# Kernel tuning notes

Hardware: AMD Instinct MI355X
Metric: run time of the kernel (lower is better)

The kernel has to match this reference:

```python
import math
import jax, jax.numpy as jnp
from jax import lax
import numpy as np


D_MODEL = 1024
BATCH = 1
SEQ = 16384
DEPTH = 1
DEC_BATCH = 16
DEC_SEQ = 32
PAST_LEN = 4096

CHUNK = 64
Q_BLOCK = 128
N_MEM = 256
EPS = 1e-6
NEG_INF = -1e30
MLA_HEADS = 8
MLA_Q_RANK = 384
MLA_KV_RANK = 256
MLA_NOPE = 64
MLA_ROPE = 32
MLA_V = 64
MLA_THETA = 10000.0
MLA_SCALE = (MLA_NOPE + MLA_ROPE) ** -0.5
DIFF_HEADS = 8
DIFF_DC = 32
DIFF_V = 2 * DIFF_DC
DIFF_ROT = DIFF_DC // 4
ROPE_THETA = 500000.0
DIFF_SCALE = DIFF_DC ** -0.5
MEM_HEADS = 4
MEM_DH = 128
MEM_SCALE = MEM_DH ** -0.5
D_FF = 4 * D_MODEL
N_BRANCH = 3
DIFF_QK_W = DIFF_HEADS * 2 * DIFF_DC
DIFF_V_W = DIFF_HEADS * DIFF_V
MEM_W = MEM_HEADS * MEM_DH
MLA_O_W = MLA_HEADS * MLA_V
IN_SIZES = (MLA_Q_RANK, MLA_KV_RANK, MLA_ROPE, DIFF_QK_W, DIFF_QK_W, DIFF_V_W, MEM_W)
IN_SPLIT_POINTS = tuple(int(v) for v in np.cumsum(IN_SIZES)[:-1])
IN_WIDTH = int(sum(IN_SIZES))


def rmsnorm(x, g):
    xf = x.astype(jnp.float32)
    y = xf * lax.rsqrt(jnp.mean(xf * xf, axis=-1, keepdims=True) + EPS)
    return (y * g.astype(jnp.float32)).astype(x.dtype)


def rope(x, pos, rot_dim, theta):
    half = rot_dim // 2
    inv = jnp.power(jnp.float32(theta), -jnp.arange(half, dtype=jnp.float32) * (2.0 / rot_dim))
    ang = pos.astype(jnp.float32)[:, None] * inv[None, :]
    shape = (1, pos.shape[0]) + (1,) * (x.ndim - 3) + (half,)
    c = jnp.cos(ang).reshape(shape)
    s = jnp.sin(ang).reshape(shape)
    xf = x.astype(jnp.float32)
    x1 = xf[..., :half]
    x2 = xf[..., half:rot_dim]
    out = jnp.concatenate([x1 * c - x2 * s, x2 * c + x1 * s, xf[..., rot_dim:]], axis=-1)
    return out.astype(x.dtype)


def sweep_queries(fn, q_args, q_pos):
    t = q_pos.shape[0]
    if t <= Q_BLOCK or t % Q_BLOCK != 0:
        return fn(q_args, q_pos)
    nb = t // Q_BLOCK

    def to_blocks(a):
        return jnp.moveaxis(a.reshape((a.shape[0], nb, Q_BLOCK) + a.shape[2:]), 1, 0)

    def from_blocks(o):
        return jnp.moveaxis(o, 0, 1).reshape((o.shape[1], t) + o.shape[3:])

    blocks = jax.tree_util.tree_map(to_blocks, q_args)
    outs = lax.map(lambda bp: fn(bp[0], bp[1]), (blocks, q_pos.reshape(nb, Q_BLOCK)))
    return jax.tree_util.tree_map(from_blocks, outs)


def memory_kv(mem, norm_g, w_k, w_v):
    b, m, _ = mem.shape
    mn = rmsnorm(mem, norm_g)
    k = jnp.einsum('bmd,de->bme', mn, w_k).reshape(b, m, MEM_HEADS, MEM_DH)
    v = jnp.einsum('bmd,de->bme', mn, w_v).reshape(b, m, MEM_HEADS, MEM_DH)
    return k, v


def layer_forward(x, pos, past, mem_k, mem_v, p, lam_init):
    b, t, _ = x.shape
    f32 = jnp.float32
    xn = rmsnorm(x, p['pre_mix_g'])
    proj = jnp.einsum('btd,de->bte', xn, p['w_in'])
    cq, ckv, kr, dq, dk, dv, mq = jnp.split(proj, IN_SPLIT_POINTS, axis=-1)

    q = jnp.einsum('btr,re->bte', rmsnorm(cq, p['mla_q_norm_g']), p['mla_w_uq'])
    q = q.reshape(b, t, MLA_HEADS, MLA_NOPE + MLA_ROPE)
    q_nope = q[..., :MLA_NOPE]
    q_rope = rope(q[..., MLA_NOPE:], pos, MLA_ROPE, MLA_THETA)
    ckv_new = rmsnorm(ckv, p['mla_kv_norm_g'])
    kr_new = rope(kr[:, :, None, :], pos, MLA_ROPE, MLA_THETA)[:, :, 0, :]

    dq = rope(dq.reshape(b, t, DIFF_HEADS, 2, DIFF_DC), pos, DIFF_ROT, ROPE_THETA)
    dk_new = rope(dk.reshape(b, t, DIFF_HEADS, 2, DIFF_DC), pos, DIFF_ROT, ROPE_THETA)
    dk_new = dk_new.reshape(b, t, DIFF_HEADS, DIFF_V)
    dv_new = dv.reshape(b, t, DIFF_HEADS, DIFF_V)

    mq = mq.reshape(b, t, MEM_HEADS, MEM_DH)

    if past is None:
        ckv_all, kr_all, dk_all, dv_all = ckv_new, kr_new, dk_new, dv_new
    else:
        ckv_all = jnp.concatenate([past[0], ckv_new], axis=1)
        kr_all = jnp.concatenate([past[1], kr_new], axis=1)
        dk_all = jnp.concatenate([past[2], dk_new], axis=1)
        dv_all = jnp.concatenate([past[3], dv_new], axis=1)
    s_len = ckv_all.shape[1]
    k_chunk = jnp.arange(s_len, dtype=jnp.int32) // CHUNK
    k_nope = jnp.einsum('bsr,rhn->bshn', ckv_all, p['mla_w_uk'])
    v_mla = jnp.einsum('bsr,rhv->bshv', ckv_all, p['mla_w_uv'])
    dk_all = dk_all.reshape(b, s_len, DIFF_HEADS, 2, DIFF_DC)
    lam = (jnp.exp(jnp.sum(p['diff_lq1'].astype(f32) * p['diff_lk1'].astype(f32)))
           - jnp.exp(jnp.sum(p['diff_lq2'].astype(f32) * p['diff_lk2'].astype(f32)))
           + lam_init)

    def block(qa, q_pos):
        qn, qr, qd, qm = qa
        mask = k_chunk[None, :] <= (q_pos // CHUNK)[:, None]
        s = (jnp.einsum('bthn,bshn->bhts', qn, k_nope)
             + jnp.einsum('bthe,bse->bhts', qr, kr_all)).astype(f32) * MLA_SCALE
        pm = jax.nn.softmax(jnp.where(mask, s, NEG_INF), axis=-1).astype(v_mla.dtype)
        o_a = jnp.einsum('bhts,bshv->bthv', pm, v_mla)
        sd = jnp.einsum('bthcd,bshcd->bchts', qd, dk_all).astype(f32) * DIFF_SCALE
        pd = jax.nn.softmax(jnp.where(mask, sd, NEG_INF), axis=-1)
        a = (pd[:, 0] - lam * pd[:, 1]).astype(dv_all.dtype)
        o_b = jnp.einsum('bhts,bshv->bthv', a, dv_all)
        sm = jnp.einsum('bthd,bmhd->bhtm', qm, mem_k).astype(f32) * MEM_SCALE
        pmem = jax.nn.softmax(sm, axis=-1).astype(mem_v.dtype)
        o_c = jnp.einsum('bhtm,bmhd->bthd', pmem, mem_v)
        return (o_a, o_b, o_c)

    o_a, o_b, o_c = sweep_queries(block, (q_nope, q_rope, dq, mq), pos)
    o_mla = o_a.reshape(b, t, MLA_O_W)
    o_diff = (rmsnorm(o_b, p['diff_subln_g']) * (1.0 - lam_init)).reshape(b, t, DIFF_V_W)
    o_mem = o_c.reshape(b, t, MEM_W)

    gates = jax.nn.sigmoid(jnp.einsum('btd,de->bte', xn, p['w_gate']) + p['b_gate'])
    gates = gates.reshape(b, t, N_BRANCH, D_MODEL)
    merged = (gates[:, :, 0] * jnp.einsum('bte,ed->btd', o_mla, p['w_o_mla'])
              + gates[:, :, 1] * jnp.einsum('bte,ed->btd', o_diff, p['w_o_diff'])
              + gates[:, :, 2] * jnp.einsum('bte,ed->btd', o_mem, p['w_o_mem']))
    mix = jnp.einsum('btd,de->bte', merged, p['w_out'])
    x = x + rmsnorm(mix, p['post_mix_g'])

    h = rmsnorm(x, p['pre_mlp_g'])
    u = jax.nn.relu(jnp.einsum('btd,df->btf', h, p['w_mlp_up']))
    f = jnp.einsum('btf,fd->btd', u * u, p['w_mlp_down'])
    x = x + rmsnorm(f, p['post_mlp_g'])
    return x, (ckv_new, kr_new, dk_new, dv_new)


def setup_inputs(seed: int = 0) -> dict:
    key = jax.random.key(seed)
    keys = list(jax.random.split(key, 40))

    def nrm(shape, scale=1.0):
        return scale * jax.random.normal(keys.pop(), shape, dtype=jnp.float32)

    def gain(n):
        return 1.0 + 0.05 * nrm((DEPTH, n))

    d = D_MODEL
    return {
        'x_prompt': nrm((BATCH, SEQ, d)),
        'x_sample': nrm((DEC_BATCH, DEC_SEQ, d)),
        'cache_mla_ckv': nrm((DEPTH, DEC_BATCH, PAST_LEN, MLA_KV_RANK)),
        'cache_mla_krope': nrm((DEPTH, DEC_BATCH, PAST_LEN, MLA_ROPE)),
        'cache_diff_k': nrm((DEPTH, DEC_BATCH, PAST_LEN, DIFF_HEADS, DIFF_V)),
        'cache_diff_v': nrm((DEPTH, DEC_BATCH, PAST_LEN, DIFF_HEADS, DIFF_V)),
        'cache_mem_k': nrm((DEPTH, DEC_BATCH, N_MEM, MEM_HEADS, MEM_DH)),
        'cache_mem_v': nrm((DEPTH, DEC_BATCH, N_MEM, MEM_HEADS, MEM_DH)),
        'mem_prompt': nrm((BATCH, N_MEM, d)),
        'pre_mix_g': gain(d),
        'w_in': nrm((DEPTH, d, IN_WIDTH), d ** -0.5),
        'mla_q_norm_g': gain(MLA_Q_RANK),
        'mla_w_uq': nrm((DEPTH, MLA_Q_RANK, MLA_HEADS * (MLA_NOPE + MLA_ROPE)), MLA_Q_RANK ** -0.5),
        'mla_kv_norm_g': gain(MLA_KV_RANK),
        'mla_w_uk': nrm((DEPTH, MLA_KV_RANK, MLA_HEADS, MLA_NOPE), MLA_KV_RANK ** -0.5),
        'mla_w_uv': nrm((DEPTH, MLA_KV_RANK, MLA_HEADS, MLA_V), MLA_KV_RANK ** -0.5),
        'diff_lq1': nrm((DEPTH, DIFF_DC), 0.1),
        'diff_lk1': nrm((DEPTH, DIFF_DC), 0.1),
        'diff_lq2': nrm((DEPTH, DIFF_DC), 0.1),
        'diff_lk2': nrm((DEPTH, DIFF_DC), 0.1),
        'diff_subln_g': gain(DIFF_V),
        'mem_norm_g': gain(d),
        'w_mem_k': nrm((DEPTH, d, MEM_W), d ** -0.5),
        'w_mem_v': nrm((DEPTH, d, MEM_W), d ** -0.5),
        'w_o_mla': nrm((DEPTH, MLA_O_W, d), MLA_O_W ** -0.5),
        'w_o_diff': nrm((DEPTH, DIFF_V_W, d), DIFF_V_W ** -0.5),
        'w_o_mem': nrm((DEPTH, MEM_W, d), MEM_W ** -0.5),
        'w_gate': nrm((DEPTH, d, N_BRANCH * d), d ** -0.5),
        'b_gate': nrm((DEPTH, N_BRANCH * d), 0.01),
        'w_out': nrm((DEPTH, d, d), d ** -0.5),
        'post_mix_g': gain(d),
        'pre_mlp_g': gain(d),
        'w_mlp_up': nrm((DEPTH, d, D_FF), d ** -0.5),
        'w_mlp_down': nrm((DEPTH, D_FF, d), D_FF ** -0.5),
        'post_mlp_g': gain(d),
    }


def reference(x_prompt, x_sample, cache_mla_ckv, cache_mla_krope, cache_diff_k, cache_diff_v,
              cache_mem_k, cache_mem_v, mem_prompt, pre_mix_g, w_in, mla_q_norm_g, mla_w_uq,
              mla_kv_norm_g, mla_w_uk, mla_w_uv, diff_lq1, diff_lk1, diff_lq2, diff_lk2,
              diff_subln_g, mem_norm_g, w_mem_k, w_mem_v, w_o_mla, w_o_diff, w_o_mem, w_gate,
              b_gate, w_out, post_mix_g, pre_mlp_g, w_mlp_up, w_mlp_down, post_mlp_g):
    past_len = cache_mla_ckv.shape[2]
    pos_p = jnp.arange(x_prompt.shape[1], dtype=jnp.int32)
    pos_s = past_len + jnp.arange(x_sample.shape[1], dtype=jnp.int32)
    xp, xs = x_prompt, x_sample
    p_ckv, p_kr, p_dk, p_dv, p_mk, p_mv = [], [], [], [], [], []
    s_ckv, s_kr, s_dk, s_dv = [], [], [], []
    for l in range(DEPTH):
        lam_init = 0.8 - 0.6 * math.exp(-0.3 * l)
        p = {
            'pre_mix_g': pre_mix_g[l], 'w_in': w_in[l],
            'mla_q_norm_g': mla_q_norm_g[l], 'mla_w_uq': mla_w_uq[l],
            'mla_kv_norm_g': mla_kv_norm_g[l], 'mla_w_uk': mla_w_uk[l], 'mla_w_uv': mla_w_uv[l],
            'diff_lq1': diff_lq1[l], 'diff_lk1': diff_lk1[l],
            'diff_lq2': diff_lq2[l], 'diff_lk2': diff_lk2[l], 'diff_subln_g': diff_subln_g[l],
            'w_o_mla': w_o_mla[l], 'w_o_diff': w_o_diff[l], 'w_o_mem': w_o_mem[l],
            'w_gate': w_gate[l], 'b_gate': b_gate[l], 'w_out': w_out[l],
            'post_mix_g': post_mix_g[l], 'pre_mlp_g': pre_mlp_g[l],
# ... rest of the reference not shown
```

## Files before the change

### kernel.hip

```cpp
#include <hip/hip_runtime.h>
#include <hip/hip_cooperative_groups.h>
#include <cstdio>
#include <cstdint>
namespace cg = cooperative_groups;
namespace pg8 {
#define PG8_LAS __attribute__((address_space(3)))
typedef unsigned short bf16_t;
typedef short bf16x8 __attribute__((ext_vector_type(8)));
typedef float f32x4 __attribute__((ext_vector_type(4)));
typedef unsigned u32x4 __attribute__((ext_vector_type(4)));
constexpr int BM = 256, BK = 64, HALF = 128, HTB = HALF * BK * 2  , STAGE_BYTES = 8 * HTB, NXCD = 8, WGM = 8;

__host__ __device__ __forceinline__ int lds_byte(int r, int c) { const int st = (r >> 4) * 2 + (c >> 5), rr = r & 15, cc = c & 31, ob = rr * 64 + cc * 2; return st * 1024 + (ob ^ (((ob >> 9) & 1) << 5)); }
__host__ __device__ __forceinline__ void stage_rc(int b, int& R, int& C) { const int st = b / 1024, sb = b % 1024, swz = sb ^ (((sb >> 9) & 1) << 5); R = (st >> 1) * 16 + swz / 64; C = (st & 1) * 32 + (swz % 64) / 2; }
__host__ __device__ __forceinline__ int perm32(int rho) { const int n = rho >> 4, i = rho & 15; return 8 * (i >> 2) + 4 * n + (i & 3); }

struct Unit { int pm, pn, kofs; };
struct Gemm { const bf16_t* A; const bf16_t* Bt; int M, N, K, KL; };

struct StaticOrder {
    int nM, nN, nwg, G, c;
    __host__ __device__ void init(int M, int N, int G_, int c_) { nM = M / BM; nN = N / BM; nwg = nM * nN; G = G_; c = c_; }
    __host__ __device__ bool next(int i, Unit& u) const {
        const long L = (long)i * G + c; if (L >= nwg) return false;
// ... 57 lines not shown
        if (wr == 1) PG8_BAR;
        PG8_WAIT_V(4); PG8_BAR;
        PG8_STAGE(PG8_SB(1, 0), cB + kstep, voffB); PG8_STAGE(PG8_SA(1, 0), cA + kstep, voffA); PG8_STAGE(PG8_SB(1, 1), cB + hstep + kstep, voffB);
        PG8_WAIT_V(6); PG8_BAR;
    }
    for (;;) {
        const bool has_next = S.next(ui + 1, nxt);
        const char* nA = has_next ? (const char*)g.A + (size_t)nxt.pm * tstep + (size_t)nxt.kofs * 2 : cA; const char* nB = has_next ? (const char*)g.Bt + (size_t)nxt.pn * tstep + (size_t)nxt.kofs * 2 : cB;
        _Pragma("unroll 1") for (int t = 0; t < nt; t += 2) {
            const bool last = (t == nt - 2);
            const char* a1 = cA + (size_t)(t + 1) * kstep;
            const char* a2 = last ? nA : cA + (size_t)(t + 2) * kstep; const char* b2 = last ? nB : cB + (size_t)(t + 2) * kstep;
            const char* a3 = a2 + kstep; const char* b3 = b2 + kstep;
            if (last && has_next) S.a_ready(nxt);
            if constexpr (SP2) {
            PG8_LDB(B0, 0, 0); PG8_LDB(B1, 0, 1); PG8_SCHED; PG8_LDA(At, 0, 0); PG8_STAGE(PG8_SA(1, 1), a1 + hstep, voffA);
            PG8_WAIT_V(8); PG8_WAIT_L(0); PG8_BAR; PG8_MMA(0, 0, At, B0); PG8_MMA(0, 1, At, B1); PG8_BAR; PG8_SCHED;
            PG8_LDA(At, 0, 1); PG8_STAGE(PG8_SB(0, 0), b2, voffB); PG8_STAGE(PG8_SB(0, 1), b2 + hstep, voffB); PG8_STAGE(PG8_SA(0, 0), a2, voffA);
            PG8_WAIT_V(8); PG8_WAIT_L(0); PG8_BAR; PG8_MMA(1, 0, At, B0); PG8_MMA(1, 1, At, B1); PG8_BAR; PG8_SCHED;
            PG8_LDB(B0, 1, 0); PG8_LDB(B1, 1, 1); PG8_SCHED; PG8_LDA(At, 1, 0); PG8_STAGE(PG8_SA(0, 1), a2 + hstep, voffA);
            PG8_WAIT_V(8); PG8_WAIT_L(0); PG8_BAR; PG8_MMA(0, 0, At, B0); PG8_MMA(0, 1, At, B1); PG8_BAR; PG8_SCHED;
            PG8_LDA(At, 1, 1); PG8_STAGE(PG8_SB(1, 0), b3, voffB); PG8_STAGE(PG8_SB(1, 1), b3 + hstep, voffB); PG8_STAGE(PG8_SA(1, 0), a3, voffA);
            PG8_WAIT_V(8); PG8_WAIT_L(0); PG8_BAR; PG8_MMA(1, 0, At, B0); PG8_MMA(1, 1, At, B1); PG8_BAR; PG8_SCHED;
            } else {
            PG8_LDB(B0, 0, 0); PG8_SCHED; PG8_LDA(At, 0, 0); PG8_STAGE(PG8_SA(1, 1), a1 + hstep, voffA);
            PG8_WAIT_L(8); PG8_BAR; PG8_WAIT_L(0); PG8_MMA(0, 0, At, B0); PG8_BAR; PG8_SCHED;
            PG8_LDB(B1, 0, 1); PG8_STAGE(PG8_SB(0, 0), b2, voffB);
            PG8_BAR; PG8_WAIT_L(0); PG8_MMA(0, 1, At, B1); PG8_BAR;
            PG8_LDA(At, 0, 1); PG8_STAGE(PG8_SA(0, 0), a2, voffA);
            PG8_BAR; PG8_WAIT_L(0); PG8_MMA(1, 0, At, B0); PG8_BAR; PG8_SCHED;
            PG8_STAGE(PG8_SB(0, 1), b2 + hstep, voffB);
            PG8_WAIT_V(6); PG8_BAR; PG8_MMA(1, 1, At, B1); PG8_BAR;
            PG8_LDB(B0, 1, 0); PG8_SCHED; PG8_LDA(At, 1, 0); PG8_STAGE(PG8_SA(0, 1), a2 + hstep, voffA);
            PG8_WAIT_L(8); PG8_BAR; PG8_WAIT_L(0); PG8_MMA(0, 0, At, B0); PG8_BAR; PG8_SCHED;
            PG8_LDB(B1, 1, 1); PG8_STAGE(PG8_SB(1, 0), b3, voffB);
            PG8_BAR; PG8_WAIT_L(0); PG8_MMA(0, 1, At, B1); PG8_BAR;
            PG8_LDA(At, 1, 1); PG8_STAGE(PG8_SA(1, 0), a3, voffA);
            PG8_BAR; PG8_WAIT_L(0); PG8_MMA(1, 0, At, B0); PG8_BAR; PG8_SCHED;
            PG8_STAGE(PG8_SB(1, 1), b3 + hstep, voffB);
            PG8_WAIT_V(6); PG8_BAR; PG8_MMA(1, 1, At, B1); PG8_BAR;
            }
        }
        if constexpr (ALIGN_EPI) { if (wr == 0) PG8_BAR; }
        if constexpr (!Epi::AFTER_DRAIN) { E(acc, cur, wr, wc, fr, fq); S.done(cur); }
        if (!has_next) break;
#pragma unroll
// ... 109 lines not shown
DI float bf_hi(unsigned u) { return __uint_as_float(u & 0xffff0000u); }
DI float wave_sum(float v) {
#pragma unroll
    for (int o = 1; o < 64; o <<= 1) v += __shfl_xor(v, o);
    return v;
}
DI int row_pos(int row) { return row < SEQ ? row : PAST + ((row - SEQ) & 31); }
DI int row_krow(int row) { if (row < SEQ) return row; const int rs = row - SEQ; return SEQ + (rs >> 5) * SKEYS + PAST + (rs & 31); }
DI float* out_row(float* out, int row, size_t offP, size_t offS, int W) { return row < SEQ ? out + offP + (size_t)row * W : out + offS + (size_t)(row - SEQ) * W; }

#define EPI_ROWS_BEGIN _Pragma("unroll") for (int ai = 0; ai < 2; ++ai) _Pragma("unroll") for (int m = 0; m < 4; ++m) { int row = row0 + ai * 128 + m * 16; asm volatile("" : "+v"(row)); f32x4 v0 = acc[ai][bj][m][0], v1 = acc[ai][bj][m][1];
#define EPI_ROWS_END asm volatile("" ::: "memory"); }

#ifndef TST_GATE
#define TST_GATE 1
#endif
#ifndef TST_KR
#define TST_KR 1
#endif
#ifndef TST_DQ
#define TST_DQ 1
#endif
struct EpiP1 {
    static constexpr bool PERM = true, AFTER_DRAIN = false;
    bf16* CQ; bf16* KR; bf16* DQ; bf16* DKP; bf16* DVP; bf16* MQ; bf16* G; float* out; const float* bgate; const float* tabm; const float* tabd;
    DI void operator()(const f32x4 (&acc)[2][2][4][2], const pg8::Unit& u, int wr, int wc, int fr, int fq) const {
        const int row0 = u.pm * 256 + wr * 64 + fr;
#pragma unroll
        for (int bj = 0; bj < 2; ++bj) {
            const int cgp = u.pn * 256 + bj * 128 + wc * 32;
            const int c = cgp + 8 * fq;
            if (TST_GATE && cgp >= INWP) {
                const int gc = c - INWP;
                EPI_ROWS_BEGIN
                    v0 += *(const f32x4*)(bgate + gc); v1 += *(const f32x4*)(bgate + gc + 4);
#pragma unroll
                    for (int e = 0; e < 4; ++e) { v0[e] = 1.f / (1.f + __expf(-v0[e])); v1[e] = 1.f / (1.f + __expf(-v1[e])); }
                    *(u32x4*)(G + (size_t)row * 3072 + gc) = pk8(v0, v1);
                EPI_ROWS_END
            } else if (cgp < 384) {
                EPI_ROWS_BEGIN
                    *(u32x4*)(CQ + (size_t)row * 384 + c) = pk8(v0, v1);
                EPI_ROWS_END
            } else if (cgp < 640) {
                EPI_ROWS_BEGIN
                    float* p = out_row(out, row, O_PCKV, O_SCKV, 256) + (c - 384);
                    *(f32x4*)p = v0; *(f32x4*)(p + 4) = v1;
// ... 26 lines not shown
                    else {
                        float* p = out_row(out, row, O_PDK, O_SDK, 512) + (c - 1184);
                        *(f32x4*)p = v0; *(f32x4*)(p + 4) = v1;
                        if (row < SEQ) *(u32x4*)(DKP + (size_t)row * 512 + (c - 1184)) = pk8(v0, v1);
                    }
                EPI_ROWS_END
            } else if (cgp < 2208) {
                EPI_ROWS_BEGIN
                    float* p = out_row(out, row, O_PDV, O_SDV, 512) + (c - 1696);
                    *(f32x4*)p = v0; *(f32x4*)(p + 4) = v1;
                    if (row < SEQ) *(u32x4*)(DVP + (size_t)row * 512 + (c - 1696)) = pk8(v0, v1);
                EPI_ROWS_END
            } else if (cgp < 2720) {
                EPI_ROWS_BEGIN
                    v0 *= C_MEM; v1 *= C_MEM;
                    *(u32x4*)(MQ + (size_t)row * 512 + (c - 2208)) = pk8(v0, v1);
                EPI_ROWS_END
            }
        }
    }
};

struct EpiMemKV {
    static constexpr bool PERM = true, AFTER_DRAIN = false;
    float* out; bf16* MK; bf16* MV;
    DI void operator()(const f32x4 (&acc)[2][2][4][2], const pg8::Unit& u, int wr, int wc, int fr, int fq) const {
        const int row0 = u.pm * 256 + wr * 64 + fr;
#pragma unroll
        for (int bj = 0; bj < 2; ++bj) {
            const int c = u.pn * 256 + bj * 128 + wc * 32 + 8 * fq;
            const bool isk = c < 512; const int cc = isk ? c : c - 512;
            float* ob = out + (isk ? O_PMK : O_PMV); bf16* bb = isk ? MK : MV;
            EPI_ROWS_BEGIN
                float* p = ob + (size_t)row * 512 + cc; *(f32x4*)p = v0; *(f32x4*)(p + 4) = v1;
                *(u32x4*)(bb + (size_t)row * 512 + cc) = pk8(v0, v1);
            EPI_ROWS_END
        }
    }
};

struct EpiUQ {
    static constexpr bool PERM = true, AFTER_DRAIN = false;
    bf16* QM; const float* tabm;
    DI void operator()(const f32x4 (&acc)[2][2][4][2], const pg8::Unit& u, int wr, int wc, int fr, int fq) const {
        const int row0 = u.pm * 256 + wr * 64 + fr;
#pragma unroll
        for (int bj = 0; bj < 2; ++bj) {
            const int cgp = u.pn * 256 + bj * 128 + wc * 32; const int c = cgp + 8 * fq;
            const bool isrope = ((cgp >> 5) % 3) == 2;
            if (isrope) {
                EPI_ROWS_BEGIN
                    f32x4 p0, p1;
#pragma unroll
                    for (int e = 0; e < 4; ++e) { p0[e] = __shfl_xor(v0[e], 32); p1[e] = __shfl_xor(v1[e], 32); }
                    const float* tb = tabm + (size_t)row_pos(row) * 32 + 8 * (fq & 1);
                    const f32x4 c0 = *(const f32x4*)tb, c1 = *(const f32x4*)(tb + 4), s0 = *(const f32x4*)(tb + 16), s1 = *(const f32x4*)(tb + 20);
                    f32x4 o0, o1;
                    if (fq < 2) { o0 = v0 * c0 - p0 * s0; o1 = v1 * c1 - p1 * s1; } else { o0 = v0 * c0 + p0 * s0; o1 = v1 * c1 + p1 * s1; }
                    o0 *= C_MLA; o1 *= C_MLA;
                    *(u32x4*)(QM + (size_t)row * 768 + c) = pk8(o0, o1);
                    asm volatile("" ::: "memory");
                EPI_ROWS_END
            } else {
                EPI_ROWS_BEGIN
                    v0 *= C_MLA; v1 *= C_MLA;
                    *(u32x4*)(QM + (size_t)row * 768 + c) = pk8(v0, v1);
                EPI_ROWS_END
            }
        }
    }
};

struct EpiBf16Split {
    static constexpr bool PERM = true, AFTER_DRAIN = false;
    bf16* A; bf16* B;
    DI void operator()(const f32x4 (&acc)[2][2][4][2], const pg8::Unit& u, int wr, int wc, int fr, int fq) const {
        const int row0 = u.pm * 256 + wr * 64 + fr;
#pragma unroll
        for (int bj = 0; bj < 2; ++bj) {
            const int c = u.pn * 256 + bj * 128 + wc * 32 + 8 * fq;
            bf16* bb = c < 512 ? A + c : B + (c - 512);
            EPI_ROWS_BEGIN
                *(u32x4*)(bb + (size_t)row * 512) = pk8(v0, v1);
            EPI_ROWS_END
        }
    }
};

template <int BR> struct EpiMerge {
    static constexpr bool PERM = true, AFTER_DRAIN = false;
    const bf16* G; float* MRG; bf16* MRGB;
    DI void operator()(const f32x4 (&acc)[2][2][4][2], const pg8::Unit& u, int wr, int wc, int fr, int fq) const {
        const int row0 = u.pm * 256 + wr * 64 + fr;
#pragma unroll
        for (int bj = 0; bj < 2; ++bj) {
            const int c = u.pn * 256 + bj * 128 + wc * 32 + 8 * fq;
            EPI_ROWS_BEGIN
                const u32x4 g = *(const u32x4*)(G + (size_t)row * 3072 + BR * 1024 + c);
                const f32x4 g0 = {bf_lo(g.x), bf_hi(g.x), bf_lo(g.y), bf_hi(g.y)}, g1 = {bf_lo(g.z), bf_hi(g.z), bf_lo(g.w), bf_hi(g.w)};
                v0 *= g0; v1 *= g1;
                float* p = MRG + (size_t)row * 1024 + c;
                if (BR > 0) { v0 += *(const f32x4*)p; v1 += *(const f32x4*)(p + 4); }
                if (BR < 2) { *(f32x4*)p = v0; *(f32x4*)(p + 4) = v1; }
                else *(u32x4*)(MRGB + (size_t)row * 1024 + c) = pk8(v0, v1);
            EPI_ROWS_END
        }
    }
};

struct EpiF32 {
    static constexpr bool PERM = true, AFTER_DRAIN = false;
    float* O; int ldc;
    DI void operator()(const f32x4 (&acc)[2][2][4][2], const pg8::Unit& u, int wr, int wc, int fr, int fq) const {
        const int row0 = u.pm * 256 + wr * 64 + fr;
#pragma unroll
        for (int bj = 0; bj < 2; ++bj) {
            const int c = u.pn * 256 + bj * 128 + wc * 32 + 8 * fq;
            EPI_ROWS_BEGIN
                float* p = O + (size_t)row * ldc + c; *(f32x4*)p = v0; *(f32x4*)(p + 4) = v1;
            EPI_ROWS_END
        }
    }
};

struct EpiUp {
    static constexpr bool PERM = true, AFTER_DRAIN = false;
    bf16* U;
    DI void operator()(const f32x4 (&acc)[2][2][4][2], const pg8::Unit& u, int wr, int wc, int fr, int fq) const {
        const int row0 = u.pm * 256 + wr * 64 + fr;
#pragma unroll
        for (int bj = 0; bj < 2; ++bj) {
            const int c = u.pn * 256 + bj * 128 + wc * 32 + 8 * fq;
            EPI_ROWS_BEGIN
#pragma unroll
                for (int e = 0; e < 4; ++e) { const float a = fmaxf(v0[e], 0.f), b = fmaxf(v1[e], 0.f); v0[e] = a * a; v1[e] = b * b; }
                *(u32x4*)(U + (size_t)row * DFF + c) = pk8(v0, v1);
            EPI_ROWS_END
        }
    }
};

struct PieceOrder {
    int S, KL, G, c;
    DI bool next(int i, pg8::Unit& u) const { const int L = i * G + c; if (L >= 8 * S) return false; const int tile = L / S, sl = L % S; u.pm = 64 + (tile >> 2); u.pn = tile & 3; u.kofs = sl * KL; return true; }
    DI void a_ready(const pg8::Unit&) const {}
    DI void done(const pg8::Unit&) const {}
};
struct EpiPart {
    static constexpr bool PERM = true, AFTER_DRAIN = false;
    float* P; int KSH;
    DI void operator()(const f32x4 (&acc)[2][2][4][2], const pg8::Unit& u, int wr, int wc, int fr, int fq) const {
        const int row0 = (u.pm - 64) * 256 + wr * 64 + fr; float* base = P + (size_t)(u.kofs >> KSH) * (512 * 1024);
#pragma unroll
        for (int bj = 0; bj < 2; ++bj) {
            const int c = u.pn * 256 + bj * 128 + wc * 32 + 8 * fq;
            EPI_ROWS_BEGIN
                float* p = base + (size_t)row * 1024 + c; *(f32x4*)p = v0; *(f32x4*)(p + 4) = v1;
            EPI_ROWS_END
        }
    }
};

struct Chunk { u32x4 a, b; };
template <bool F32> DI void ld_chunk(Chunk& c, const void* base, size_t eoff, bool valid) {
    c.a = (u32x4){0u, 0u, 0u, 0u}; c.b = (u32x4){0u, 0u, 0u, 0u};
    if (valid) {
        if (F32) { const __attribute__((address_space(1))) float* p = (const __attribute__((address_space(1))) float*)base + eoff; c.a = *(const __attribute__((address_space(1))) u32x4*)p; c.b = *(const __attribute__((address_space(1))) u32x4*)(p + 4); }
        else { c.a = *(const __attribute__((address_space(1))) u32x4*)((const __attribute__((address_space(1))) bf16*)base + eoff); }
    }
}
#define GASP __attribute__((address_space(1)))
template <bool F32> DI void ld_chunk2(Chunk& c, const GASP unsigned char* p, bool valid) {
// ... 161 lines not shown
#undef AT_COMMIT
#undef AT_QKC
#undef AT_SM
#undef AT_PHA
#undef AT_PHB
#undef AT_VRD
#undef AT_PVM
#undef AT_BAR
    if (active) {
        const int qi = wave * 32 + r;
        float inv[NS];
#pragma unroll
        for (int c = 0; c < NS; ++c) { const float lt = lrun[c] + __shfl_xor(lrun[c], 32); inv[c] = 1.f / lt; }
        float rs = 1.f;
        if (MODE == 1) {
            float ss = 0.f;
#pragma unroll
            for (int d = 0; d < NDB; ++d)
#pragma unroll
                for (int i = 0; i < 16; ++i) { const float v = o[0][d][i] * inv[0] - a.lam * (o[NS - 1][d][i] * inv[NS - 1]); o[0][d][i] = v; ss += v * v; }
            ss += __shfl_xor(ss, 32);
            rs = rsqrtf(ss * (1.f / 64.f) + EPSN) * (1.f - LAM_INIT);
        } else rs = inv[0];
        bf16* op = a.O + (size_t)(a.qrow0 + qi) * 512;
#pragma unroll
        for (int d = 0; d < NDB; ++d)
#pragma unroll
            for (int g4 = 0; g4 < 4; ++g4) {
                const int dc = d * 32 + 8 * g4 + 4 * h;
                float w0 = o[0][d][4 * g4] * rs, w1 = o[0][d][4 * g4 + 1] * rs, w2 = o[0][d][4 * g4 + 2] * rs, w3 = o[0][d][4 * g4 + 3] * rs;
                if (MODE == 1) { const f32x4 gg = *(const f32x4*)(a.subg + dc); w0 *= gg[0]; w1 *= gg[1]; w2 *= gg[2]; w3 *= gg[3]; }
                u32x2 w; w.x = pk2(w0, w1); w.y = pk2(w2, w3);
                if (qi < a.nq) *(u32x2*)(op + dc) = w;
            }
    }
}

DI void p0_transpose_item(const float* W, int K, int N, bf16* WT, int row_off, LAS float* scr, int item, int lane) {
    const int nblk = N / 32, kb = item / nblk, nb = item % nblk, k0 = 64 * kb, n0 = 32 * nb;
#pragma unroll 8
    for (int i = 0; i < 32; ++i) { const int kk = 2 * i + (lane >> 5); scr[kk * 33 + (lane & 31)] = W[(size_t)(k0 + kk) * N + n0 + (lane & 31)]; }
    asm volatile("s_waitcnt lgkmcnt(0)" ::: "memory");
    const int c = lane & 7;
#pragma unroll
    for (int j = 0; j < 4; ++j) { const int n = (lane >> 3) + 8 * j; const LAS float* s = scr + (8 * c) * 33 + n;
        u32x4 o; o.x = pk2(s[0 * 33], s[1 * 33]); o.y = pk2(s[2 * 33], s[3 * 33]); o.z = pk2(s[4 * 33], s[5 * 33]); o.w = pk2(s[6 * 33], s[7 * 33]);
        *(u32x4*)(WT + (size_t)(row_off + n0 + n) * K + k0 + 8 * c) = o; }
    asm volatile("s_waitcnt lgkmcnt(0)" ::: "memory");
}
DI void rms_row_1024(const float* xrow, const float* g, bf16* orow, int lane) {
    const f32x4* xr = (const f32x4*)xrow + lane; const f32x4* gr = (const f32x4*)g + lane;
    f32x4 v[4]; float s = 0.f;
#pragma unroll
    for (int j = 0; j < 4; ++j) { v[j] = xr[64 * j]; s += (v[j].x * v[j].x + v[j].y * v[j].y) + (v[j].z * v[j].z + v[j].w * v[j].w); }
    const float rstd = rsqrtf(wave_sum(s) * (1.f / 1024.f) + EPSN);
    u32x2* o8 = (u32x2*)orow + lane;
#pragma unroll
    for (int j = 0; j < 4; ++j) { const f32x4 gg = gr[64 * j]; u32x2 w; w.x = pk2(v[j].x * rstd * gg.x, v[j].y * rstd * gg.y); w.y = pk2(v[j].z * rstd * gg.z, v[j].w * rstd * gg.w); o8[64 * j] = w; }
}


template <int K> DI const float* inp_ld() {
    auto kp = __builtin_amdgcn_kernarg_segment_ptr();
    unsigned long long v;
    asm volatile("s_load_dwordx2 %0, %1, %2\n\ts_waitcnt lgkmcnt(0)" : "=s"(v) : "s"(kp), "n"(K * 8));
    return (const float*)(const __attribute__((address_space(1))) float*)v;
}
#define INP(k) inp_ld<k>()


// ... 111 lines not shown
#define OA ((bf16*)(ws + WS_OA))
#define MRG ((float*)(ws + WS_MRG))
#define MRGB ((bf16*)(ws + WS_MRGB))
#define MIX ((float*)(ws + WS_MIX))
#define UB ((bf16*)(ws + WS_U))
#define TABM ((float*)(ws + WS_TABM))
#define TABD ((float*)(ws + WS_TABD))

    if (IN(0)) REPS(0) {
        PHASE_IDS
        LAS float* scr = (LAS float*)(lds + wave * 16384);
        {
            constexpr int I_IN = 16 * 85, I_G = 16 * 96, I_UQ = 6 * 24, I_UK = 4 * 16, I_MK = 16 * 16, I_O = 8 * 32, I_OUT = 16 * 32, I_UP = 16 * 128, I_DN = 64 * 32;
            constexpr int NITEMS = I_IN + I_G + I_UQ + 2 * I_UK + 2 * I_MK + 3 * I_O + I_OUT + I_UP + I_DN;
            for (int it = gw; it < NITEMS; it += NGW) {
                int r = it;
                if (r < I_IN) { p0_transpose_item(INP(10), 1024, 2720, (bf16*)(ws + W_ING), 0, scr, r, lane); continue; } r -= I_IN;
                if (r < I_G) { p0_transpose_item(INP(27), 1024, 3072, (bf16*)(ws + W_ING), INWP, scr, r, lane); continue; } r -= I_G;
                if (r < I_UQ) { p0_transpose_item(INP(12), 384, 768, (bf16*)(ws + W_UQ), 0, scr, r, lane); continue; } r -= I_UQ;
                if (r < I_UK) { p0_transpose_item(INP(14), 256, 512, (bf16*)(ws + W_UKV), 0, scr, r, lane); continue; } r -= I_UK;
                if (r < I_UK) { p0_transpose_item(INP(15), 256, 512, (bf16*)(ws + W_UKV), 512, scr, r, lane); continue; } r -= I_UK;
                if (r < I_MK) { p0_transpose_item(INP(22), 1024, 512, (bf16*)(ws + W_MEM), 0, scr, r, lane); continue; } r -= I_MK;
                if (r < I_MK) { p0_transpose_item(INP(23), 1024, 512, (bf16*)(ws + W_MEM), 512, scr, r, lane); continue; } r -= I_MK;
                if (r < I_O) { p0_transpose_item(INP(24), 512, 1024, (bf16*)(ws + W_OM), 0, scr, r, lane); continue; } r -= I_O;
                if (r < I_O) { p0_transpose_item(INP(25), 512, 1024, (bf16*)(ws + W_OM), 1024, scr, r, lane); continue; } r -= I_O;
                if (r < I_O) { p0_transpose_item(INP(26), 512, 1024, (bf16*)(ws + W_OM), 2048, scr, r, lane); continue; } r -= I_O;
                if (r < I_OUT) { p0_transpose_item(INP(29), 1024, 1024, (bf16*)(ws + W_OUT), 0, scr, r, lane); continue; } r -= I_OUT;
                if (r < I_UP) { p0_transpose_item(INP(32), 1024, 4096, (bf16*)(ws + W_UP), 0, scr, r, lane); continue; } r -= I_UP;
                p0_transpose_item(INP(33), 4096, 1024, (bf16*)(ws + W_DN), 0, scr, r, lane);
            }
        }
        if (bid == 0) for (int i = tid; i < XCD_BAR_WORDS; i += 512) __hip_atomic_store((unsigned*)ws + i, 0u, RLX_AGENT);
        for (int i = gw * 64 + lane; i < 96 * 1024 / 8; i += NGW * 64) *(u32x4*)((bf16*)(ws + W_ING) + (size_t)2720 * 1024 + (size_t)i * 8) = (u32x4){0u, 0u, 0u, 0u};
        for (int m = gw; m < MROWS + NMEM; m += NGW) {
            if (m < SEQ) rms_row_1024(INP(0) + (size_t)m * DM, INP(9), XN + (size_t)m * DM, lane);
            else if (m < MROWS) rms_row_1024(INP(1) + (size_t)(m - SEQ) * DM, INP(9), XN + (size_t)m * DM, lane);
            else rms_row_1024(INP(8) + (size_t)(m - MROWS) * DM, INP(21), MRGB + (size_t)(m - MROWS) * DM, lane);
        }
        for (int i = gw; i < NSB * PAST; i += NGW) {
            const int b = i >> 12, s = i & 4095;
            const f32x4 v = *((const f32x4*)(INP(2) + (size_t)i * 256) + lane);
            u32x2 w; w.x = pk2(v.x, v.y); w.y = pk2(v.z, v.w);
            *((u32x2*)(LAT + (size_t)(SEQ + b * SKEYS + s) * 256) + lane) = w;
        }
        for (int i = gw; i < NSB * PAST / 8; i += NGW) {
            const int rowi = i * 8 + (lane >> 3); const int b = rowi >> 12, s = rowi & 4095;
            const f32x4 v = *((const f32x4*)(INP(3) + (size_t)rowi * 32) + (lane & 7));
            u32x2 w; w.x = pk2(v.x, v.y); w.y = pk2(v.z, v.w);
            *((u32x2*)(KR + (size_t)(SEQ + b * SKEYS + s) * 32) + (lane & 7)) = w;
// ... 77 lines not shown
        {
            pg8::Gemm g{LAT, (const bf16*)(ws + W_UKV), MKROWS, 1024, 256}; pg8::StaticOrder S; S.init(MKROWS, 1024, G, bid);
            EpiBf16Split E{KN, VM};
            pg8::gemm_phase<EpiBf16Split, pg8::StaticOrder, true, true>(lds, g, S, E);
        }
#endif
    }
    SEAM(3);

#ifndef REP_P4
#define REP_P4 1
#endif
    if (IN(4)) for (int rep_ = 0; rep_ < REP_P4; ++rep_) {
        PHASE_IDS
        float lam;
        {
            float sa = 0.f, sb = 0.f;
            if (lane < 32) { sa = INP(16)[lane] * INP(17)[lane]; sb = INP(18)[lane] * INP(19)[lane]; }
            sa = wave_sum(sa); sb = wave_sum(sb);
            lam = expf(sa) - expf(sb) + LAM_INIT;
        }
        constexpr int BIG = 1 << 30;
#define O_MLA OA
#define O_DIFF (OA + (size_t)MROWS * 512)
#define O_MEM (OA + (size_t)2 * MROWS * 512)
#ifndef KMASK
#define KMASK 15
#endif
#define AU_INIT(a) AU a; a.lam = lam; a.subg = INP(20); a.ldo = 512; a.Kb = nullptr; a.Vb = nullptr; a.Kr = KR; a.ldkr = 32; a.nsplit = BIG; a.ldk = 512; a.ldv = 512; a.limbase = BIG / 2;
#ifndef REP_MLA
#define REP_MLA 1
#endif
        if (KMASK & 1) for (int rp_ = 0; rp_ < REP_MLA; ++rp_) for (int it = bid; it < (rp_ == 0 ? 384 : 256); it += G) {
            const int ne = it < 256 ? 2 : 1;
#pragma unroll 1
            for (int e = 0; e < ne; ++e) {
                AU_INIT(a)
                if (it < 256) { const int head = it & 7, pair = it >> 3, qb = e == 0 ? 63 - pair : pair;
                    a.qrow0 = qb * 256; a.nq = 256; a.nkeys = (qb + 1) * 256; a.limbase = 4 * qb;
                    a.Q = QM + head * 96; a.ldq = 768; a.Ka = KN + head * 64; a.Va = VM + head * 64; a.O = O_MLA + head * 64;
                } else { const int jj = it - 256, b = jj >> 3, head = jj & 7; const size_t k0 = (size_t)SEQ + (size_t)b * SKEYS;
                    a.qrow0 = SEQ + b * 32; a.nq = 32; a.nkeys = SKEYS;
                    a.Q = QM + head * 96; a.ldq = 768; a.Ka = KN + k0 * 512 + head * 64; a.Kr = KR + k0 * 32; a.Va = VM + k0 * 512 + head * 64; a.O = O_MLA + head * 64; }
                attn_unit<0, false>(lds, a, tid);
            }
        }
#ifndef REP_DIFF
#define REP_DIFF 1
// ... 10 lines not shown
        }
        if (KMASK & 4) for (int it = (bid + G / 2) % G; it < 128; it += G) {
            AU_INIT(a)
            const int b = it >> 3, head = it & 7;
            a.qrow0 = SEQ + b * 32; a.nq = 32; a.nkeys = SKEYS; a.Q = DQ + head * 64; a.ldq = 512; a.nsplit = PAST;
            a.Ka = INP(4) + (size_t)b * PAST * 512 + head * 64; a.Kb = out + O_SDK + (size_t)b * 32 * 512 + head * 64;
            a.Va = INP(5) + (size_t)b * PAST * 512 + head * 64; a.Vb = out + O_SDV + (size_t)b * 32 * 512 + head * 64;
            a.O = O_DIFF + head * 64;
            attn_unit<1, true>(lds, a, tid);
        }
        if (KMASK & 8) for (int it = bid; it < 320; it += G) {
            AU_INIT(a)
            a.nkeys = NMEM; a.ldq = 512;
            if (it < 256) { const int qb = it >> 2, hm = it & 3; a.qrow0 = qb * 256; a.nq = 256; a.Q = MQ + hm * 128; a.Ka = MKB + hm * 128; a.Va = MVB + hm * 128; a.O = O_MEM + hm * 128; }
            else { const int jj = it - 256, b = jj >> 2, hm = jj & 3; a.qrow0 = SEQ + b * 32; a.nq = 32; a.Q = MQ + hm * 128;
                a.Ka = MKB + (size_t)(1 + b) * NMEM * 512 + hm * 128; a.Va = MVB + (size_t)(1 + b) * NMEM * 512 + hm * 128; a.O = O_MEM + hm * 128; }
            attn_unit<2, false>(lds, a, tid);
        }
#undef AU_INIT
    }
    SEAM(4);

    if (IN(5)) REPS(5) {
        const bf16* WOM = (const bf16*)(ws + W_OM);
        { pg8::Gemm g{OA, WOM, MROWS, 1024, 512}; pg8::StaticOrder S; S.init(MROWS, 1024, G, bid); EpiMerge<0> E{GB, MRG, MRGB};
          pg8::gemm_phase<EpiMerge<0>, pg8::StaticOrder, true, true>(lds, g, S, E); }
        { pg8::Gemm g{OA + (size_t)MROWS * 512, WOM + (size_t)1024 * 512, MROWS, 1024, 512}; pg8::StaticOrder S; S.init(MROWS, 1024, G, bid); EpiMerge<1> E{GB, MRG, MRGB};
          pg8::gemm_phase<EpiMerge<1>, pg8::StaticOrder, true, true>(lds, g, S, E); }
        { pg8::Gemm g{OA + (size_t)2 * MROWS * 512, WOM + (size_t)2048 * 512, MROWS, 1024, 512}; pg8::StaticOrder S; S.init(MROWS, 1024, G, bid); EpiMerge<2> E{GB, MRG, MRGB};
          pg8::gemm_phase<EpiMerge<2>, pg8::StaticOrder, true, true>(lds, g, S, E); }
    }
    SEAM(5);

    if (IN(6)) REPS(6) {
        { pg8::Gemm g{MRGB, (const bf16*)(ws + W_OUT), SEQ, 1024, 1024, 0}; pg8::StaticOrder S; S.init(SEQ, 1024, G, bid); EpiF32 E{MIX, 1024};
          pg8::gemm_phase<EpiF32, pg8::StaticOrder, true, true>(lds, g, S, E); }
        { int kl = 128; asm volatile("" : "+s"(kl));
          pg8::Gemm g{MRGB, (const bf16*)(ws + W_OUT), MROWS, 1024, 1024, kl}; PieceOrder S{8, kl, G, (bid + 96) % G}; EpiPart E{(float*)(ws + WS_PART), 7};
          pg8::gemm_phase<EpiPart, PieceOrder, true, true>(lds, g, S, E); }
    }
    SEAM(6);

    if (IN(7)) REPS(7) {
        PHASE_IDS
        for (int row = gw; row < MROWS; row += NGW) {
            const float* xr = row < SEQ ? INP(0) + (size_t)row * DM : INP(1) + (size_t)(row - SEQ) * DM;
            const f32x4* mr = (const f32x4*)(MIX + (size_t)row * DM) + lane;
            f32x4 v[4]; float s = 0.f;
#pragma unroll
            for (int j = 0; j < 4; ++j) {
                if (row < SEQ) v[j] = mr[64 * j];
                else { const f32x4* pr = (const f32x4*)((const float*)(ws + WS_PART) + (size_t)(row - SEQ) * DM) + lane + 64 * j; v[j] = pr[0];
#pragma unroll
// ... 84 lines not shown
```

Before: 2.259 ms.

## Fuse three branch output projections into one K-concatenated GEMM with mid-loop gate rescaling

```diff
diff --git a/kernel.hip b/kernel.hip
--- a/kernel.hip
+++ b/kernel.hip
@@ -103,6 +103,7 @@
             PG8_WAIT_V(8); PG8_WAIT_L(0); PG8_BAR; PG8_MMA(0, 0, At, B0); PG8_MMA(0, 1, At, B1); PG8_BAR; PG8_SCHED;
             PG8_LDA(At, 1, 1); PG8_STAGE(PG8_SB(1, 0), b3, voffB); PG8_STAGE(PG8_SB(1, 1), b3 + hstep, voffB); PG8_STAGE(PG8_SA(1, 0), a3, voffA);
             PG8_WAIT_V(8); PG8_WAIT_L(0); PG8_BAR; PG8_MMA(1, 0, At, B0); PG8_MMA(1, 1, At, B1); PG8_BAR; PG8_SCHED;
+            if constexpr (Epi::MID) { if (!last && ((t + 2) & 7) == 0) { E.mid(acc, cur, wr, wc, fr, fq, (t + 2) >> 3); PG8_SCHED; } }
             } else {
             PG8_LDB(B0, 0, 0); PG8_SCHED; PG8_LDA(At, 0, 0); PG8_STAGE(PG8_SA(1, 1), a1 + hstep, voffA);
             PG8_WAIT_L(8); PG8_BAR; PG8_WAIT_L(0); PG8_MMA(0, 0, At, B0); PG8_BAR; PG8_SCHED;
@@ -258,7 +259,7 @@
 #define TST_DQ 1
 #endif
 struct EpiP1 {
-    static constexpr bool PERM = true, AFTER_DRAIN = false;
+    static constexpr bool PERM = true, AFTER_DRAIN = false, MID = false;
     bf16* CQ; bf16* KR; bf16* DQ; bf16* DKP; bf16* DVP; bf16* MQ; bf16* G; float* out; const float* bgate; const float* tabm; const float* tabd;
     DI void operator()(const f32x4 (&acc)[2][2][4][2], const pg8::Unit& u, int wr, int wc, int fr, int fq) const {
         const int row0 = u.pm * 256 + wr * 64 + fr;
@@ -331,7 +332,7 @@
 };
 
 struct EpiMemKV {
-    static constexpr bool PERM = true, AFTER_DRAIN = false;
+    static constexpr bool PERM = true, AFTER_DRAIN = false, MID = false;
     float* out; bf16* MK; bf16* MV;
     DI void operator()(const f32x4 (&acc)[2][2][4][2], const pg8::Unit& u, int wr, int wc, int fr, int fq) const {
         const int row0 = u.pm * 256 + wr * 64 + fr;
@@ -349,7 +350,7 @@
 };
 
 struct EpiUQ {
-    static constexpr bool PERM = true, AFTER_DRAIN = false;
+    static constexpr bool PERM = true, AFTER_DRAIN = false, MID = false;
     bf16* QM; const float* tabm;
     DI void operator()(const f32x4 (&acc)[2][2][4][2], const pg8::Unit& u, int wr, int wc, int fr, int fq) const {
         const int row0 = u.pm * 256 + wr * 64 + fr;
@@ -381,7 +382,7 @@
 };
 
 struct EpiBf16Split {
-    static constexpr bool PERM = true, AFTER_DRAIN = false;
+    static constexpr bool PERM = true, AFTER_DRAIN = false, MID = false;
     bf16* A; bf16* B;
     DI void operator()(const f32x4 (&acc)[2][2][4][2], const pg8::Unit& u, int wr, int wc, int fr, int fq) const {
         const int row0 = u.pm * 256 + wr * 64 + fr;
@@ -397,7 +398,7 @@
 };
 
 template <int BR> struct EpiMerge {
-    static constexpr bool PERM = true, AFTER_DRAIN = false;
+    static constexpr bool PERM = true, AFTER_DRAIN = false, MID = false;
     const bf16* G; float* MRG; bf16* MRGB;
     DI void operator()(const f32x4 (&acc)[2][2][4][2], const pg8::Unit& u, int wr, int wc, int fr, int fq) const {
         const int row0 = u.pm * 256 + wr * 64 + fr;
@@ -417,8 +418,44 @@
     }
 };
 
+struct EpiMergeK {
+    static constexpr bool PERM = true, AFTER_DRAIN = false, MID = true;
+    const bf16* G; bf16* MRGB;
+    static DI void gates8(const bf16* p, f32x4& g0, f32x4& g1) { const u32x4 g = *(const u32x4*)p;
+        g0 = (f32x4){bf_lo(g.x), bf_hi(g.x), bf_lo(g.y), bf_hi(g.y)}; g1 = (f32x4){bf_lo(g.z), bf_hi(g.z), bf_lo(g.w), bf_hi(g.w)};
+#pragma unroll
+        for (int e = 0; e < 4; ++e) { g0[e] = fmaxf(g0[e], 1e-18f); g1[e] = fmaxf(g1[e], 1e-18f); } }
+    DI void mid(f32x4 (&acc)[2][2][4][2], const pg8::Unit& u, int wr, int wc, int fr, int fq, int br) const {
+        const int row0 = u.pm * 256 + wr * 64 + fr;
+#pragma unroll
+        for (int bj = 0; bj < 2; ++bj) {
+            const int c = u.pn * 256 + bj * 128 + wc * 32 + 8 * fq;
+#pragma unroll
+            for (int ai = 0; ai < 2; ++ai)
+#pragma unroll
+                for (int m = 0; m < 4; ++m) { int row = row0 + ai * 128 + m * 16; asm volatile("" : "+v"(row));
+                    f32x4 p0, p1, c0, c1; gates8(G + (size_t)row * 3072 + (br - 1) * 1024 + c, p0, p1); gates8(G + (size_t)row * 3072 + br * 1024 + c, c0, c1);
+#pragma unroll
+                    for (int e = 0; e < 4; ++e) { acc[ai][bj][m][0][e] *= p0[e] * __builtin_amdgcn_rcpf(c0[e]); acc[ai][bj][m][1][e] *= p1[e] * __builtin_amdgcn_rcpf(c1[e]); }
+                    asm volatile("" ::: "memory"); }
+        }
+    }
+    DI void operator()(const f32x4 (&acc)[2][2][4][2], const pg8::Unit& u, int wr, int wc, int fr, int fq) const {
+        const int row0 = u.pm * 256 + wr * 64 + fr;
+#pragma unroll
+        for (int bj = 0; bj < 2; ++bj) {
+            const int c = u.pn * 256 + bj * 128 + wc * 32 + 8 * fq;
+            EPI_ROWS_BEGIN
+                f32x4 g0, g1; gates8(G + (size_t)row * 3072 + 2048 + c, g0, g1);
+                v0 *= g0; v1 *= g1;
+                *(u32x4*)(MRGB + (size_t)row * 1024 + c) = pk8(v0, v1);
+            EPI_ROWS_END
+        }
+    }
+};
+
 struct EpiF32 {
-    static constexpr bool PERM = true, AFTER_DRAIN = false;
+    static constexpr bool PERM = true, AFTER_DRAIN = false, MID = false;
     float* O; int ldc;
     DI void operator()(const f32x4 (&acc)[2][2][4][2], const pg8::Unit& u, int wr, int wc, int fr, int fq) const {
         const int row0 = u.pm * 256 + wr * 64 + fr;
@@ -433,7 +470,7 @@
 };
 
 struct EpiUp {
-    static constexpr bool PERM = true, AFTER_DRAIN = false;
+    static constexpr bool PERM = true, AFTER_DRAIN = false, MID = false;
     bf16* U;
     DI void operator()(const f32x4 (&acc)[2][2][4][2], const pg8::Unit& u, int wr, int wc, int fr, int fq) const {
         const int row0 = u.pm * 256 + wr * 64 + fr;
@@ -456,7 +493,7 @@
     DI void done(const pg8::Unit&) const {}
 };
 struct EpiPart {
-    static constexpr bool PERM = true, AFTER_DRAIN = false;
+    static constexpr bool PERM = true, AFTER_DRAIN = false, MID = false;
     float* P; int KSH;
     DI void operator()(const f32x4 (&acc)[2][2][4][2], const pg8::Unit& u, int wr, int wc, int fr, int fq) const {
         const int row0 = (u.pm - 64) * 256 + wr * 64 + fr; float* base = P + (size_t)(u.kofs >> KSH) * (512 * 1024);
@@ -664,7 +701,7 @@
             ss += __shfl_xor(ss, 32);
             rs = rsqrtf(ss * (1.f / 64.f) + EPSN) * (1.f - LAM_INIT);
         } else rs = inv[0];
-        bf16* op = a.O + (size_t)(a.qrow0 + qi) * 512;
+        bf16* op = a.O + (size_t)(a.qrow0 + qi) * 1536;
 #pragma unroll
         for (int d = 0; d < NDB; ++d)
 #pragma unroll
@@ -678,7 +715,8 @@
     }
 }
 
-DI void p0_transpose_item(const float* W, int K, int N, bf16* WT, int row_off, LAS float* scr, int item, int lane) {
+DI void p0_transpose_item(const float* W, int K, int N, bf16* WT, int row_off, LAS float* scr, int item, int lane, int ldw = 0, int kcol = 0) {
+    if (ldw == 0) ldw = K;
     const int nblk = N / 32, kb = item / nblk, nb = item % nblk, k0 = 64 * kb, n0 = 32 * nb;
 #pragma unroll 8
     for (int i = 0; i < 32; ++i) { const int kk = 2 * i + (lane >> 5); scr[kk * 33 + (lane & 31)] = W[(size_t)(k0 + kk) * N + n0 + (lane & 31)]; }
@@ -687,7 +725,7 @@
 #pragma unroll
     for (int j = 0; j < 4; ++j) { const int n = (lane >> 3) + 8 * j; const LAS float* s = scr + (8 * c) * 33 + n;
         u32x4 o; o.x = pk2(s[0 * 33], s[1 * 33]); o.y = pk2(s[2 * 33], s[3 * 33]); o.z = pk2(s[4 * 33], s[5 * 33]); o.w = pk2(s[6 * 33], s[7 * 33]);
-        *(u32x4*)(WT + (size_t)(row_off + n0 + n) * K + k0 + 8 * c) = o; }
+        *(u32x4*)(WT + (size_t)(row_off + n0 + n) * ldw + kcol + k0 + 8 * c) = o; }
     asm volatile("s_waitcnt lgkmcnt(0)" ::: "memory");
 }
 DI void rms_row_1024(const float* xrow, const float* g, bf16* orow, int lane) {
@@ -845,9 +883,9 @@
                 if (r < I_UK) { p0_transpose_item(INP(15), 256, 512, (bf16*)(ws + W_UKV), 512, scr, r, lane); continue; } r -= I_UK;
                 if (r < I_MK) { p0_transpose_item(INP(22), 1024, 512, (bf16*)(ws + W_MEM), 0, scr, r, lane); continue; } r -= I_MK;
                 if (r < I_MK) { p0_transpose_item(INP(23), 1024, 512, (bf16*)(ws + W_MEM), 512, scr, r, lane); continue; } r -= I_MK;
-                if (r < I_O) { p0_transpose_item(INP(24), 512, 1024, (bf16*)(ws + W_OM), 0, scr, r, lane); continue; } r -= I_O;
-                if (r < I_O) { p0_transpose_item(INP(25), 512, 1024, (bf16*)(ws + W_OM), 1024, scr, r, lane); continue; } r -= I_O;
-                if (r < I_O) { p0_transpose_item(INP(26), 512, 1024, (bf16*)(ws + W_OM), 2048, scr, r, lane); continue; } r -= I_O;
+                if (r < I_O) { p0_transpose_item(INP(24), 512, 1024, (bf16*)(ws + W_OM), 0, scr, r, lane, 1536, 0); continue; } r -= I_O;
+                if (r < I_O) { p0_transpose_item(INP(25), 512, 1024, (bf16*)(ws + W_OM), 0, scr, r, lane, 1536, 512); continue; } r -= I_O;
+                if (r < I_O) { p0_transpose_item(INP(26), 512, 1024, (bf16*)(ws + W_OM), 0, scr, r, lane, 1536, 1024); continue; } r -= I_O;
                 if (r < I_OUT) { p0_transpose_item(INP(29), 1024, 1024, (bf16*)(ws + W_OUT), 0, scr, r, lane); continue; } r -= I_OUT;
                 if (r < I_UP) { p0_transpose_item(INP(32), 1024, 4096, (bf16*)(ws + W_UP), 0, scr, r, lane); continue; } r -= I_UP;
                 p0_transpose_item(INP(33), 4096, 1024, (bf16*)(ws + W_DN), 0, scr, r, lane);
@@ -971,8 +1009,8 @@
         }
         constexpr int BIG = 1 << 30;
 #define O_MLA OA
-#define O_DIFF (OA + (size_t)MROWS * 512)
-#define O_MEM (OA + (size_t)2 * MROWS * 512)
+#define O_DIFF (OA + 512)
+#define O_MEM (OA + 1024)
 #ifndef KMASK
 #define KMASK 15
 #endif
@@ -1029,13 +1067,8 @@
     SEAM(4);
 
     if (IN(5)) REPS(5) {
-        const bf16* WOM = (const bf16*)(ws + W_OM);
-        { pg8::Gemm g{OA, WOM, MROWS, 1024, 512}; pg8::StaticOrder S; S.init(MROWS, 1024, G, bid); EpiMerge<0> E{GB, MRG, MRGB};
-          pg8::gemm_phase<EpiMerge<0>, pg8::StaticOrder, true, true>(lds, g, S, E); }
-        { pg8::Gemm g{OA + (size_t)MROWS * 512, WOM + (size_t)1024 * 512, MROWS, 1024, 512}; pg8::StaticOrder S; S.init(MROWS, 1024, G, bid); EpiMerge<1> E{GB, MRG, MRGB};
-          pg8::gemm_phase<EpiMerge<1>, pg8::StaticOrder, true, true>(lds, g, S, E); }
-        { pg8::Gemm g{OA + (size_t)2 * MROWS * 512, WOM + (size_t)2048 * 512, MROWS, 1024, 512}; pg8::StaticOrder S; S.init(MROWS, 1024, G, bid); EpiMerge<2> E{GB, MRG, MRGB};
-          pg8::gemm_phase<EpiMerge<2>, pg8::StaticOrder, true, true>(lds, g, S, E); }
+        pg8::Gemm g{OA, (const bf16*)(ws + W_OM), MROWS, 1024, 1536, 0}; pg8::StaticOrder S; S.init(MROWS, 1024, G, bid); EpiMergeK E{GB, MRGB};
+        pg8::gemm_phase<EpiMergeK, pg8::StaticOrder, true, true>(lds, g, S, E);
     }
     SEAM(5);
 
```

New measurement: 2.211 ms. 2.1% less time.
